# Kernel tuning notes

Measured on AMD Instinct MI355X. Metric: run time of the kernel, lower is better.

The kernel has to match this reference:

```python
import jax
import jax.numpy as jnp
from jax import lax
import numpy as np

D_MODEL = 1024
BATCH = 2
SEQ = 8192
DEPTH = 2

HEAD_DIM = 64
D_MIX = D_MODEL
FOX_HEADS = D_MIX // (4 * HEAD_DIM)
FOX_WIDTH = FOX_HEADS * HEAD_DIM
CONV_CH = D_MIX // 4
CONV_TAPS = 31
NSA_HEADS = D_MIX // (2 * HEAD_DIM)
NSA_WIDTH = NSA_HEADS * HEAD_DIM
NSA_KV_GROUPS = 2
NSA_HPG = NSA_HEADS // NSA_KV_GROUPS
NSA_KV_WIDTH = NSA_KV_GROUPS * HEAD_DIM
N_BRANCH = 3
CMP_LEN = 32
CMP_STRIDE = 16
CMP_HIDDEN = 256
SLC_LEN = 64
SLC_TOPK = 16
WINDOW = 512
Q_BLOCK = 128
ROPE_THETA = 500000.0
ROPE_DIM = HEAD_DIM // 4
EPS = 1e-6
NEG_INF = -1e30
FORCED_SCORE = 1e4
IN_SIZES = (FOX_WIDTH, FOX_WIDTH, FOX_WIDTH, FOX_HEADS, FOX_WIDTH,
            2 * CONV_CH, CONV_CH,
            NSA_WIDTH, NSA_KV_WIDTH, NSA_KV_WIDTH, NSA_KV_WIDTH, NSA_KV_WIDTH,
            NSA_KV_WIDTH, NSA_KV_WIDTH, NSA_HEADS * N_BRANCH, NSA_WIDTH)
D_IN = sum(IN_SIZES)


def rms_norm(x, g):
    xf = x.astype(jnp.float32)
    y = xf * lax.rsqrt(jnp.mean(xf * xf, axis=-1, keepdims=True) + EPS)
    return (y * g.astype(jnp.float32)).astype(x.dtype)


def masked_softmax(s, mask):
    s = jnp.where(mask, s.astype(jnp.float32), NEG_INF)
    return jnp.where(mask, jax.nn.softmax(s, axis=-1), 0.0)


def rope(x, pos):
    half = ROPE_DIM // 2
    inv = ROPE_THETA ** (-jnp.arange(0, ROPE_DIM, 2, dtype=jnp.float32) / ROPE_DIM)
    ang = pos.astype(jnp.float32)[:, None] * inv[None, :]
    cos = jnp.cos(ang)[None, :, None, :].astype(x.dtype)
    sin = jnp.sin(ang)[None, :, None, :].astype(x.dtype)
    x1, x2, rest = x[..., :half], x[..., half:ROPE_DIM], x[..., ROPE_DIM:]
    return jnp.concatenate([x1 * cos - x2 * sin, x1 * sin + x2 * cos, rest], axis=-1)


def fox_attention(q, k, v, f_logit):
    B, T, H, Dh = q.shape
    c = jnp.cumsum(jax.nn.log_sigmoid(f_logit.astype(jnp.float32)), axis=1)
    c = jnp.transpose(c, (0, 2, 1))
    scale = Dh ** -0.5
    kpos = jnp.arange(T)

    def block(i):
        qs = i * Q_BLOCK
        tq = qs + jnp.arange(Q_BLOCK)
        qb = lax.dynamic_slice_in_dim(q, qs, Q_BLOCK, axis=1)
        cb = lax.dynamic_slice_in_dim(c, qs, Q_BLOCK, axis=2)
        s = jnp.einsum('bqhd,bkhd->bhqk', qb, k).astype(jnp.float32) * scale
        s = s + cb[..., :, None] - c[:, :, None, :]
        p = masked_softmax(s, tq[:, None] >= kpos[None, :])
        return jnp.einsum('bhqk,bkhd->bqhd', p.astype(v.dtype), v)

    o = lax.map(block, jnp.arange(T // Q_BLOCK))
    return jnp.moveaxis(o, 0, 1).reshape(B, T, H * Dh)


def conformer_conv(u, conv_w, conv_b, ln_g, ln_b, w_pw):
    a, b = jnp.split(u, 2, axis=-1)
    y = a * jax.nn.sigmoid(b)
    C = y.shape[-1]
    y = lax.conv_general_dilated(
        y, conv_w[:, None, :].astype(y.dtype), window_strides=(1,),
        padding=[(CONV_TAPS - 1, 0)], dimension_numbers=('NWC', 'WIO', 'NWC'),
        feature_group_count=C) + conv_b
    yf = y.astype(jnp.float32)
    mu = jnp.mean(yf, axis=-1, keepdims=True)
    var = jnp.mean(jnp.square(yf - mu), axis=-1, keepdims=True)
    yn = ((yf - mu) * lax.rsqrt(var + EPS) * ln_g + ln_b).astype(y.dtype)
    return jax.nn.silu(yn) @ w_pw


def nsa_attention(q, kc, vc, ks, vs, kw, vw, gate_logit,
                  pe_k, pe_v, k_w1, k_w2, v_w1, v_w2):
    B, T, H, Dh = q.shape
    G = NSA_KV_GROUPS
    dt = q.dtype
    scale = Dh ** -0.5
    pos = jnp.arange(T)
    q = rope(q, pos)
    ks = rope(ks, pos)
    kw = rope(kw, pos)

    n_cmp = (T - CMP_LEN) // CMP_STRIDE + 1
    cmp_start = jnp.arange(n_cmp) * CMP_STRIDE
    cmp_end = cmp_start + CMP_LEN - 1
    cmp_idx = cmp_start[:, None] + jnp.arange(CMP_LEN)[None, :]

    def compress(x, pe, w1, w2):
        blk = x[:, cmp_idx] + pe[None, None, :, None, :]
        blk = jnp.transpose(blk, (0, 1, 3, 2, 4)).reshape(B, n_cmp, G, CMP_LEN * Dh)
        hid = jax.nn.gelu(jnp.einsum('bngi,ih->bngh', blk, w1))
        return jnp.einsum('bngh,ho->bngo', hid, w2)

    k_cmp = rope(compress(kc, pe_k, k_w1, k_w2), cmp_end)
    v_cmp = compress(vc, pe_v, v_w1, v_w2)

    n_slc = T // SLC_LEN
    k_sel = jnp.transpose(ks.reshape(B, n_slc, SLC_LEN, G, Dh), (0, 3, 1, 2, 4))
    v_sel = jnp.transpose(vs.reshape(B, n_slc, SLC_LEN, G, Dh), (0, 3, 1, 2, 4))
    slc_start = jnp.arange(n_slc) * SLC_LEN
    overlap = ((cmp_start[:, None] < slc_start[None, :] + SLC_LEN) &
               (cmp_end[:, None] >= slc_start[None, :])).astype(jnp.float32)
    topk = min(SLC_TOPK, n_slc)
    bi = jnp.arange(B)[:, None, None, None]
    gi = jnp.arange(G)[None, :, None, None]

    kw_p = jnp.pad(kw, ((0, 0), (WINDOW, 0), (0, 0), (0, 0)))
    vw_p = jnp.pad(vw, ((0, 0), (WINDOW, 0), (0, 0), (0, 0)))

    gates = jax.nn.sigmoid(gate_logit.astype(jnp.float32)).reshape(B, T, G, NSA_HPG, N_BRANCH)
    qg = q.reshape(B, T, G, NSA_HPG, Dh)

    def block(i):
        qs = i * Q_BLOCK
        tq = qs + jnp.arange(Q_BLOCK)
        qb = lax.dynamic_slice_in_dim(qg, qs, Q_BLOCK, axis=1)

        s = jnp.einsum('bqghd,bngd->bghqn', qb, k_cmp) * scale
        p_cmp = masked_softmax(s, cmp_end[None, :] <= tq[:, None])
        o_cmp = jnp.einsum('bghqn,bngd->bqghd', p_cmp.astype(dt), v_cmp)

        imp = jnp.einsum('bghqn,nj->bgqj', p_cmp, overlap)
        cur = tq // SLC_LEN
        j = jnp.arange(n_slc)[None, :]
        forced = (j == 0) | (j == cur[:, None]) | (j == cur[:, None] - 1)
        imp = jnp.where(forced, FORCED_SCORE,
                        jnp.where(slc_start[None, :] <= tq[:, None], imp, NEG_INF))
        _, idx = lax.top_k(imp, topk)
        k_g = k_sel[bi, gi, idx]
        v_g = v_sel[bi, gi, idx].reshape(B, G, Q_BLOCK, topk * SLC_LEN, Dh)
        s = jnp.einsum('bqghd,bgqksd->bghqks', qb, k_g) * scale
        s = s.reshape(B, G, NSA_HPG, Q_BLOCK, topk * SLC_LEN)
        key_pos = (idx[..., None] * SLC_LEN + jnp.arange(SLC_LEN)).reshape(
            B, G, 1, Q_BLOCK, topk * SLC_LEN)
        p_slc = masked_softmax(s, key_pos <= tq[:, None])
        o_slc = jnp.einsum('bghqm,bgqmd->bqghd', p_slc.astype(dt), v_g)

        kwb = lax.dynamic_slice_in_dim(kw_p, qs, WINDOW + Q_BLOCK, axis=1)
        vwb = lax.dynamic_slice_in_dim(vw_p, qs, WINDOW + Q_BLOCK, axis=1)
        sp = qs - WINDOW + jnp.arange(WINDOW + Q_BLOCK)
        wmask = ((sp[None, :] >= 0) & (sp[None, :] <= tq[:, None]) &
                 (tq[:, None] - sp[None, :] < WINDOW))
        s = jnp.einsum('bqghd,bkgd->bghqk', qb, kwb) * scale
        o_win = jnp.einsum('bghqk,bkgd->bqghd', masked_softmax(s, wmask).astype(dt), vwb)

        gb = lax.dynamic_slice_in_dim(gates, qs, Q_BLOCK, axis=1)
        o = gb[..., 0:1] * o_cmp + gb[..., 1:2] * o_slc + gb[..., 2:3] * o_win
        return o.astype(dt)

    o = lax.map(block, jnp.arange(T // Q_BLOCK))
    return jnp.moveaxis(o, 0, 1).reshape(B, T, H * Dh)


def hybrid_layer(x, norm_g, w_in, fox_b, conv_w, conv_b, conv_ln_g, conv_ln_b,
                 conv_pw, cmp_pe_k, cmp_pe_v, cmp_k_w1, cmp_k_w2, cmp_v_w1,
                 cmp_v_w2, w_out):
    B, T, _ = x.shape
    h = rms_norm(x, norm_g)
    z = h @ w_in
    split_points = np.cumsum(IN_SIZES)[:-1].tolist()
    (fq, fk, fv, ff, f_gate, glu_in, c_gate,
     nq, nkc, nvc, nks, nvs, nkw, nvw, n_gl, n_gate) = jnp.split(z, split_points, axis=-1)

    def heads(t, n):
        return t.reshape(B, T, n, HEAD_DIM)

    o_a = fox_attention(heads(fq, FOX_HEADS), heads(fk, FOX_HEADS),
                        heads(fv, FOX_HEADS), ff + fox_b) * jax.nn.silu(f_gate)
    o_b = conformer_conv(glu_in, conv_w, conv_b, conv_ln_g, conv_ln_b,
                         conv_pw) * jax.nn.silu(c_gate)
    o_c = nsa_attention(heads(nq, NSA_HEADS), heads(nkc, NSA_KV_GROUPS),
                        heads(nvc, NSA_KV_GROUPS), heads(nks, NSA_KV_GROUPS),
                        heads(nvs, NSA_KV_GROUPS), heads(nkw, NSA_KV_GROUPS),
                        heads(nvw, NSA_KV_GROUPS), n_gl, cmp_pe_k, cmp_pe_v,
                        cmp_k_w1, cmp_k_w2, cmp_v_w1, cmp_v_w2) * jax.nn.silu(n_gate)
    mixed = jnp.concatenate([o_a, o_b, o_c], axis=-1)
    return x + mixed @ w_out


def setup_inputs(seed: int = 0) -> dict:
    key = jax.random.key(seed)
    k = jax.random.split(key, 18)
    L = DEPTH

    def nrm(kk, shape, scale):
        return scale * jax.random.normal(kk, shape, jnp.float32)

    return {
        'x': nrm(k[0], (BATCH, SEQ, D_MODEL), 1.0),
        'norm_g': 1.0 + nrm(k[1], (L, D_MODEL), 0.02),
        'w_in': nrm(k[2], (L, D_MODEL, D_IN), D_MODEL ** -0.5),
        'fox_b': 3.0 + nrm(k[3], (L, FOX_HEADS), 0.5),
        'conv_w': nrm(k[4], (L, CONV_TAPS, CONV_CH), CONV_TAPS ** -0.5),
        'conv_b': nrm(k[5], (L, CONV_CH), 0.02),
        'conv_ln_g': 1.0 + nrm(k[6], (L, CONV_CH), 0.02),
        'conv_ln_b': nrm(k[7], (L, CONV_CH), 0.02),
        'conv_pw': nrm(k[8], (L, CONV_CH, CONV_CH), CONV_CH ** -0.5),
        'cmp_pe_k': nrm(k[9], (L, CMP_LEN, HEAD_DIM), 0.1),
        'cmp_pe_v': nrm(k[10], (L, CMP_LEN, HEAD_DIM), 0.1),
        'cmp_k_w1': nrm(k[11], (L, CMP_LEN * HEAD_DIM, CMP_HIDDEN), (CMP_LEN * HEAD_DIM) ** -0.5),
        'cmp_k_w2': nrm(k[12], (L, CMP_HIDDEN, HEAD_DIM), CMP_HIDDEN ** -0.5),
        'cmp_v_w1': nrm(k[13], (L, CMP_LEN * HEAD_DIM, CMP_HIDDEN), (CMP_LEN * HEAD_DIM) ** -0.5),
        'cmp_v_w2': nrm(k[14], (L, CMP_HIDDEN, HEAD_DIM), CMP_HIDDEN ** -0.5),
        'w_out': nrm(k[15], (L, D_MIX, D_MODEL), D_MIX ** -0.5),
        'final_g': 1.0 + nrm(k[16], (D_MODEL,), 0.02),
    }


def reference(x, norm_g, w_in, fox_b, conv_w, conv_b, conv_ln_g, conv_ln_b,
              conv_pw, cmp_pe_k, cmp_pe_v, cmp_k_w1, cmp_k_w2, cmp_v_w1,
              cmp_v_w2, w_out, final_g):
    for l in range(DEPTH):
        x = hybrid_layer(x, norm_g[l], w_in[l], fox_b[l], conv_w[l], conv_b[l],
                         conv_ln_g[l], conv_ln_b[l], conv_pw[l], cmp_pe_k[l],
                         cmp_pe_v[l], cmp_k_w1[l], cmp_k_w2[l], cmp_v_w1[l],
                         cmp_v_w2[l], w_out[l])
    return rms_norm(x, final_g)
```

## Files before the change

### kernel.hip

```cpp
#include <hip/hip_runtime.h>
#include <hip/hip_cooperative_groups.h>
#include <cstdio>
namespace cg = cooperative_groups;

#ifndef PROBE_REP
#define PROBE_REP 0
#endif
#ifndef EN_FOX
#define EN_FOX 1
#endif
#ifndef EN_NSA
#define EN_NSA 1
#endif

typedef unsigned short u16;
using bf16x8 = __attribute__((ext_vector_type(8))) short;
using f32x16 = __attribute__((ext_vector_type(16))) float;
using u32x4 = __attribute__((ext_vector_type(4))) unsigned;
using u32x2 = __attribute__((ext_vector_type(2))) unsigned;
using f32x4 = __attribute__((ext_vector_type(4))) float;
typedef __attribute__((ext_vector_type(2))) __bf16 bf2_t;
#define DI __device__ __forceinline__
#define EXP2(x) __builtin_amdgcn_exp2f(x)
#define MFMA(a, b, c) __builtin_amdgcn_mfma_f32_32x32x16_bf16((a), (b), (c), 0, 0, 0)

constexpr int T_ = 8192;
constexpr int BT = 16384;
constexpr int NPAD = 3712;
constexpr float LOG2E = 1.4426950408889634f;
constexpr int LDS_BYTES = 67584;

constexpr size_t SZ_WINT = (size_t)NPAD * 1024 * 2;
constexpr size_t OFF_WINT = 0;
constexpr size_t OFF_WOUTT = OFF_WINT + 2 * SZ_WINT;
constexpr size_t OFF_PWT = OFF_WOUTT + 2 * (size_t)1024 * 1024 * 2;
constexpr size_t OFF_W1T = OFF_PWT + 2 * (size_t)256 * 256 * 2;
constexpr size_t OFF_W2T = OFF_W1T + 4 * (size_t)256 * 2048 * 2;
constexpr size_t OFF_CBIAS = OFF_W2T + 4 * (size_t)128 * 256 * 2;
constexpr size_t OFF_ROPE = OFF_CBIAS + 4 * 256 * 4;
constexpr size_t OFF_H = OFF_ROPE + (size_t)8192 * 8 * 2 * 4;
constexpr size_t OFF_OSC = OFF_H;
constexpr size_t OFF_FQ = OFF_H + (size_t)BT * 1024 * 2;
constexpr size_t OFF_FK = OFF_FQ + (size_t)BT * 256 * 2;
constexpr size_t OFF_FVT = OFF_FK + (size_t)BT * 256 * 2;
constexpr size_t OFF_FLOG = OFF_FVT + (size_t)BT * 256 * 2;
constexpr size_t OFF_GATE = OFF_FLOG + (size_t)BT * 4 * 4;
constexpr size_t OFF_GLU = OFF_GATE + (size_t)BT * 1024 * 2;
constexpr size_t OFF_NQ = OFF_GLU + (size_t)BT * 512 * 2;
constexpr size_t OFF_KC = OFF_NQ + (size_t)BT * 512 * 2;
constexpr size_t SZ_KV = (size_t)BT * 128 * 2;
constexpr size_t OFF_VC = OFF_KC + SZ_KV;
constexpr size_t OFF_KS = OFF_VC + SZ_KV;
constexpr size_t OFF_VST = OFF_KS + SZ_KV;
constexpr size_t OFF_KW = OFF_VST + SZ_KV;
constexpr size_t OFF_VWT = OFF_KW + SZ_KV;
constexpr size_t OFF_NGL = OFF_VWT + SZ_KV;
constexpr size_t OFF_KCMP = OFF_NGL + (size_t)BT * 24 * 4;
constexpr size_t OFF_VCMPT = OFF_KCMP + (size_t)4 * 512 * 64 * 2;
constexpr size_t OFF_HID = OFF_VCMPT + (size_t)4 * 512 * 64 * 2;
constexpr size_t OFF_CONVA = OFF_HID + (size_t)32 * 128 * 256 * 2;
constexpr size_t OFF_MIXED = OFF_CONVA + (size_t)BT * 256 * 2;
constexpr size_t OFF_KN2 = OFF_MIXED + (size_t)BT * 1024 * 2;
constexpr size_t OFF_CNT = OFF_KN2 + 256;
constexpr size_t OFF_BAR = OFF_CNT + 256;
constexpr size_t OFF_WTAIL = OFF_BAR + 16384;
constexpr size_t WS_TOTAL = OFF_WTAIL + (size_t)2 * 32 * 1024 * 4;
static_assert(WS_TOTAL <= (size_t)256 * 1024 * 1024, "ws too large");

struct Params {
  const float* x; const float* norm_g; const float* w_in; const float* fox_b; const float* conv_w; const float* conv_b;
  const float* conv_ln_g; const float* conv_ln_b; const float* conv_pw; const float* cmp_pe_k; const float* cmp_pe_v;
  const float* cmp_k_w1; const float* cmp_k_w2; const float* cmp_v_w1; const float* cmp_v_w2; const float* w_out; const float* final_g;
  float* out; char* ws;
};

DI int ltid() { int t = threadIdx.x; asm volatile("" : "+v"(t)); return t; }
DI char* lptr(char* q) { int z = 0; asm volatile("" : "+s"(z)); return q + z; }
#define LDSP(T, a) ((__attribute__((address_space(3))) T*)(a))
DI int tl_of(int ni) { const int t = ltid(); return ((t >> 6) << 4) + 8 * ni + ((t & 31) >> 2); }
DI int h_of() { return (ltid() >> 5) & 1; }
DI u16 f2bf(float x) { __bf16 b = (__bf16)x; return __builtin_bit_cast(u16, b); }
DI unsigned pk2(float x, float y) { bf2_t v; v[0] = (__bf16)x; v[1] = (__bf16)y; return __builtin_bit_cast(unsigned, v); }
DI float bf2f(u16 v) { return __uint_as_float(((unsigned)v) << 16); }
DI float bflo(unsigned v) { return __uint_as_float(v << 16); }
DI float bfhi(unsigned v) { return __uint_as_float(v & 0xffff0000u); }
DI int vperm16(int t) { return (t & ~15) | (t & 3) | ((t & 4) << 1) | ((t & 8) >> 1); }
DI int crow(int reg, int h) { return (reg & 3) + 8 * (reg >> 2) + 4 * h; }
DI float siluf(float x) { return x / (1.f + __expf(-x)); }
DI float sigmf(float x) { return 1.f / (1.f + __expf(-x)); }
DI float geluf(float x) { return 0.5f * x * (1.f + tanhf(0.7978845608028654f * (x + 0.044715f * x * x * x))); }
DI int swz(int row, int chunk) { return row * 128 + ((chunk ^ ((row >> 1) & 7)) << 4); }
DI void zero_acc(f32x16 (&a)[2][2]) {
#pragma unroll
  for (int i = 0; i < 2; ++i)
#pragma unroll
    for (int j = 0; j < 2; ++j)
#pragma unroll
      for (int k = 0; k < 16; ++k) a[i][j][k] = 0.f;
}

DI int swz32(int row, int chunk) { return row * 64 + ((chunk ^ ((row >> 2) & 3)) << 4); }
template <bool SWAP>
DI void gemm_tile(const u16* __restrict__ A, long lda, const u16* __restrict__ B, long ldb, int K, unsigned lds, f32x16 (&acc)[2][2]) {
  const int tid = ltid(), lane = tid & 63, w = tid >> 6, wr = w >> 1, wc = w & 1, r = lane & 31, h = lane >> 5;
  zero_acc(acc);
  const int lrow = tid >> 2, lch = tid & 3;
  const u16* ga = A + (long)lrow * lda + lch * 8;
  const u16* gb = B + (long)lrow * ldb + lch * 8;
  const long a64 = 64 * lda, b64 = 64 * ldb;
  const int n2 = K >> 6;
  u32x4 a0[4], a1[4], b0[4], b1[4];
#define GLOAD(S, J) { S[0] = *(const u32x4*)(ga + (J) * 32); S[1] = *(const u32x4*)(ga + a64 + (J) * 32); S[2] = *(const u32x4*)(gb + (J) * 32); S[3] = *(const u32x4*)(gb + b64 + (J) * 32); }
#define SWRITE(S, OFF) { const unsigned bb = lds + (OFF); *LDSP(u32x4, bb + swz32(lrow, lch)) = S[0]; *LDSP(u32x4, bb + swz32(lrow + 64, lch)) = S[1]; \
                         *LDSP(u32x4, bb + 8192 + swz32(lrow, lch)) = S[2]; *LDSP(u32x4, bb + 8192 + swz32(lrow + 64, lch)) = S[3]; }
#define COMPUTE(OFF) { const unsigned As = lds + (OFF); const unsigned Bs = As + 8192; \
    _Pragma("unroll") for (int ks = 0; ks < 2; ++ks) { bf16x8 af[2], bf[2]; \
      _Pragma("unroll") for (int i = 0; i < 2; ++i) { af[i] = *LDSP(bf16x8, As + swz32(64 * wr + 32 * i + r, 2 * ks + h)); bf[i] = *LDSP(bf16x8, Bs + swz32(64 * wc + 32 * i + r, 2 * ks + h)); } \
      _Pragma("unroll") for (int mi = 0; mi < 2; ++mi) _Pragma("unroll") for (int ni = 0; ni < 2; ++ni) { \
        if (SWAP) acc[mi][ni] = MFMA(bf[ni], af[mi], acc[mi][ni]); else acc[mi][ni] = MFMA(af[mi], bf[ni], acc[mi][ni]); } } }
  GLOAD(a0, 0)
  GLOAD(a1, 1)
  if (n2 > 1) { GLOAD(b0, 2) GLOAD(b1, 3) }
  __syncthreads();
  SWRITE(a0, 0)
  SWRITE(a1, 16384)
  if (n2 > 2) { GLOAD(a0, 4) GLOAD(a1, 5) }
  __syncthreads();
  int t = 0;
  while (true) {
    COMPUTE(0)
    COMPUTE(16384)
    if (t + 1 < n2) { SWRITE(b0, 32768) SWRITE(b1, 49152) }
    if (t + 3 < n2) { GLOAD(b0, 2 * (t + 3)) GLOAD(b1, 2 * (t + 3) + 1) }
    __syncthreads();
    if (++t >= n2) break;
    COMPUTE(32768)
    COMPUTE(49152)
    if (t + 1 < n2) { SWRITE(a0, 0) SWRITE(a1, 16384) }
    if (t + 3 < n2) { GLOAD(a0, 2 * (t + 3)) GLOAD(a1, 2 * (t + 3) + 1) }
    __syncthreads();
    if (++t >= n2) break;
  }
#undef GLOAD
#undef SWRITE
#undef COMPUTE
}

DI int win_srccol(int n) {
  if (n < 768) return n;
  if (n < 3072) return n + 4;
  if (n < 3584) return n + 28;
  int i = n - 3584;
  if (i < 4) return 768 + i;
  if (i < 28) return 3076 + (i - 4);
  return -1;
}

DI void transpose_tile(const float* __restrict__ src, int ld, int K, int mapkind, int nsrc, u16* __restrict__ dst, int k0, int n0, unsigned lds) {
  const int tid = ltid(), j = tid & 63, i0 = tid >> 6;
  const int n = n0 + j;
  const int sc = mapkind ? win_srccol(n) : (n < nsrc ? n : -1);
  float v[16];
#pragma unroll
  for (int it = 0; it < 16; ++it) v[it] = (sc >= 0) ? src[(size_t)(k0 + i0 + 4 * it) * ld + sc] : 0.f;
  __syncthreads();
#pragma unroll
  for (int it = 0; it < 16; ++it) *LDSP(float, lds + 4 * ((i0 + 4 * it) * 65 + j)) = v[it];
  __syncthreads();
  const int jn = tid >> 2, kc = (tid & 3) * 16;
  u32x4 o0, o1;
#pragma unroll
  for (int e = 0; e < 4; ++e) {
    o0[e] = pk2(*LDSP(float, lds + 4 * ((kc + 2 * e) * 65 + jn)), *LDSP(float, lds + 4 * ((kc + 2 * e + 1) * 65 + jn)));
    o1[e] = pk2(*LDSP(float, lds + 4 * ((kc + 8 + 2 * e) * 65 + jn)), *LDSP(float, lds + 4 * ((kc + 8 + 2 * e + 1) * 65 + jn)));
  }
  u16* dp = dst + (size_t)(n0 + jn) * K + k0 + kc;
  *(u32x4*)dp = o0;
  *(u32x4*)(dp + 8) = o1;
}

constexpr int P0_PER_LAYER = 928 + 256 + 16 + 256 + 16;
DI void phase0_item(const Params& p, int idx, unsigned lds) {
  const int l = idx / P0_PER_LAYER;
  int r = idx % P0_PER_LAYER;
  char* ws = lptr(p.ws);
  if (r < 928) {
    transpose_tile(p.w_in + (size_t)l * 1024 * 3612, 3612, 1024, 1, 0, (u16*)(ws + OFF_WINT + l * SZ_WINT), (r % 16) * 64, (r / 16) * 64, lds);
    return;
  }
  r -= 928;
  if (r < 256) {
    transpose_tile(p.w_out + (size_t)l * 1024 * 1024, 1024, 1024, 0, 1024, (u16*)(ws + OFF_WOUTT) + (size_t)l * 1024 * 1024, (r % 16) * 64, (r / 16) * 64, lds);
    return;
  }
  r -= 256;
  if (r < 16) {
    transpose_tile(p.conv_pw + (size_t)l * 256 * 256, 256, 256, 0, 256, (u16*)(ws + OFF_PWT) + (size_t)l * 256 * 256, (r % 4) * 64, (r / 4) * 64, lds);
    return;
  }
  r -= 16;
  if (r < 256) {
    const int kv = r >> 7; r &= 127;
    const float* src = (kv ? p.cmp_v_w1 : p.cmp_k_w1) + (size_t)l * 2048 * 256;
    transpose_tile(src, 256, 2048, 0, 256, (u16*)(ws + OFF_W1T) + (size_t)(l * 2 + kv) * 256 * 2048, (r % 32) * 64, (r / 32) * 64, lds);
    return;
  }
  r -= 256;
  {
    const int kv = r >> 3; r &= 7;
    const float* src = (kv ? p.cmp_v_w2 : p.cmp_k_w2) + (size_t)l * 256 * 64;
    transpose_tile(src, 64, 256, 0, 64, (u16*)(ws + OFF_W2T) + (size_t)(l * 2 + kv) * 128 * 256, (r % 4) * 64, (r / 4) * 64, lds);
  }
}

DI void cbias_item(const Params& p, int item, unsigned lds) {
  const int idx = item >> 3, ng = item & 7;
  const int l = idx >> 1, kv = idx & 1;
  const float* pe = (kv ? p.cmp_pe_v : p.cmp_pe_k) + (size_t)l * 2048;
  const float* w1 = (kv ? p.cmp_v_w1 : p.cmp_k_w1) + (size_t)l * 2048 * 256;
  const int tid = ltid(), nn = tid & 31, ksl = tid >> 5;
  const int n = ng * 32 + nn;
  float s0 = 0.f, s1 = 0.f, s2 = 0.f, s3 = 0.f;
  const float* wp = w1 + (size_t)(ksl * 256) * 256 + n;
  const float* pp = pe + ksl * 256;
#pragma unroll 4
  for (int i = 0; i < 256; i += 4) {
    s0 = fmaf(pp[i], wp[(size_t)i * 256], s0);
    s1 = fmaf(pp[i + 1], wp[(size_t)(i + 1) * 256], s1);
    s2 = fmaf(pp[i + 2], wp[(size_t)(i + 2) * 256], s2);
    s3 = fmaf(pp[i + 3], wp[(size_t)(i + 3) * 256], s3);
  }
  __syncthreads();
  *LDSP(float, lds + 4 * tid) = (s0 + s1) + (s2 + s3);
  __syncthreads();
  if (tid < 32) {
    float t = 0.f;
#pragma unroll
    for (int k = 0; k < 8; ++k) t += *LDSP(float, lds + 4 * (k * 32 + tid));
    ((float*)(p.ws + OFF_CBIAS))[idx * 256 + n] = t;
  }
}

DI void rope_item(const Params& p, int idx) {
  const int e = idx * 256 + ltid();
  const int pos = e >> 3, i = e & 7;
  const float inv = powf(500000.0f, -(float)(2 * i) / 16.0f);
  const float ang = (float)pos * inv;
  float2 cs; cs.x = cosf(ang); cs.y = sinf(ang);
  ((float2*)(p.ws + OFF_ROPE))[e] = cs;
}

DI void wtail_item(const Params& p, int item) {
  const int l = item >> 5, j = item & 31;
  float* dst = (float*)(p.ws + OFF_WTAIL) + (size_t)item * 1024;
  const int tid = ltid();
  const int col = (j < 4) ? 768 + j : 3076 + (j - 4);
#pragma unroll
  for (int i = 0; i < 4; ++i) {
    const int k = tid + 256 * i;
    dst[k] = (j < 28) ? p.w_in[((size_t)l * 1024 + k) * 3612 + col] : 0.f;
  }
}

DI void norm_item(const float* __restrict__ src, const float* __restrict__ g, u16* dstb, float* dstf, int item,
                  const float* __restrict__ wt, const float* __restrict__ foxb, float* flog, float* ngl) {
  const int tid_ = ltid(); const int lane = tid_ & 63, w = tid_ >> 6;
  const int row = item * 4 + w;
  const float4* s4 = (const float4*)(src + (size_t)row * 1024);
  float4 v[4];
  float ss = 0.f;
#pragma unroll
  for (int i = 0; i < 4; ++i) { v[i] = s4[lane + 64 * i]; ss += v[i].x * v[i].x + v[i].y * v[i].y + v[i].z * v[i].z + v[i].w * v[i].w; }
#pragma unroll
  for (int o = 32; o > 0; o >>= 1) ss += __shfl_xor(ss, o);
  const float rs = rsqrtf(ss * (1.0f / 1024.0f) + 1e-6f);
#pragma unroll
  for (int i = 0; i < 4; ++i) {
    float4 gg = ((const float4*)g)[lane + 64 * i];
    float4 o = {v[i].x * rs * gg.x, v[i].y * rs * gg.y, v[i].z * rs * gg.z, v[i].w * rs * gg.w};
    v[i] = o;
    if (dstb) {
      u32x2 pk; pk[0] = pk2(o.x, o.y); pk[1] = pk2(o.z, o.w);
      *(u32x2*)(dstb + (size_t)row * 1024 + (lane + 64 * i) * 4) = pk;
    } else {
      ((float4*)(dstf + (size_t)row * 1024))[lane + 64 * i] = o;
    }
  }
  if (wt) {
    float a[32];
#pragma unroll
    for (int j = 0; j < 32; ++j) {
      float acc = 0.f;
      if (j < 28) {
#pragma unroll
        for (int i = 0; i < 4; ++i) {
          const float4 ww = ((const float4*)(wt + (size_t)j * 1024))[lane + 64 * i];
          acc = fmaf(v[i].x, ww.x, acc); acc = fmaf(v[i].y, ww.y, acc); acc = fmaf(v[i].z, ww.z, acc); acc = fmaf(v[i].w, ww.w, acc);
        }
      }
      a[j] = acc;
    }
#pragma unroll
    for (int t = 0; t < 16; ++t) { const bool up = (lane & 32) != 0; const float send = up ? a[t] : a[t + 16]; const float keep = up ? a[t + 16] : a[t]; a[t] = keep + __shfl_xor(send, 32); }
#pragma unroll
    for (int t = 0; t < 8; ++t) { const bool up = (lane & 16) != 0; const float send = up ? a[t] : a[t + 8]; const float keep = up ? a[t + 8] : a[t]; a[t] = keep + __shfl_xor(send, 16); }
#pragma unroll
    for (int t = 0; t < 4; ++t) { const bool up = (lane & 8) != 0; const float send = up ? a[t] : a[t + 4]; const float keep = up ? a[t + 4] : a[t]; a[t] = keep + __shfl_xor(send, 8); }
#pragma unroll
    for (int t = 0; t < 2; ++t) { const bool up = (lane & 4) != 0; const float send = up ? a[t] : a[t + 2]; const float keep = up ? a[t + 2] : a[t]; a[t] = keep + __shfl_xor(send, 4); }
    { const bool up = (lane & 2) != 0; const float send = up ? a[0] : a[1]; const float keep = up ? a[1] : a[0]; a[0] = keep + __shfl_xor(send, 2); }
    a[0] += __shfl_xor(a[0], 1);
    const int col = lane >> 1;
    if ((lane & 1) == 0) {
      const float val = a[0];
      if (col < 4) {
        const float xx = val + foxb[col];
        flog[(size_t)row * 4 + col] = fminf(xx, 0.f) - __logf(1.f + __expf(-fabsf(xx)));
      } else if (col < 28) {
        ngl[(size_t)row * 24 + (col - 4)] = sigmf(val);
      }
    }
  }
}

DI void gemm1_item(const Params& p, int l, int item, unsigned lds) {
  const int mt = item / 29, nt = item % 29;
  const int m0 = mt * 128;
  char* ws = lptr(p.ws);
  const u16* A = (const u16*)(ws + OFF_H) + (size_t)m0 * 1024;
  const u16* B = (const u16*)(ws + OFF_WINT + l * SZ_WINT) + (size_t)nt * 128 * 1024;
  const bool swap = (nt == 4 || nt == 5 || nt == 21 || nt == 23);
  f32x16 acc[2][2];
  if (swap) gemm_tile<true>(A, 1024, B, 1024, 1024, lds, acc);
  else gemm_tile<false>(A, 1024, B, 1024, 1024, lds, acc);
  const int tid = ltid(), lane = tid & 63, w = tid >> 6, wr = w >> 1, wc = w & 1, r = lane & 31, h = lane >> 5;
  const int b = m0 >> 13, t0 = m0 & 8191;
  if (swap) {
    u16* base;
    if (nt == 4 || nt == 5) { const int head = (nt - 4) * 2 + wc; base = (u16*)(ws + OFF_FVT) + (size_t)(b * 4 + head) * 64 * T_; }
    else if (nt == 21) base = (u16*)(ws + OFF_VST) + (size_t)(b * 2 + wc) * 64 * T_;
    else base = (u16*)(ws + OFF_VWT) + (size_t)(b * 2 + wc) * 64 * T_;
#pragma unroll
    for (int mi = 0; mi < 2; ++mi)
#pragma unroll
      for (int ni = 0; ni < 2; ++ni)
#pragma unroll
        for (int reg = 0; reg < 16; ++reg) {
          const int d = 32 * ni + crow(reg, h);
          const int t = vperm16(t0 + 64 * wr + 32 * mi + r);
          base[(size_t)d * T_ + t] = f2bf(acc[mi][ni][reg]);
        }
    return;
  }
  if (nt < 4 || nt == 18 || nt == 19 || nt == 20 || nt == 22 || (nt >= 14 && nt <= 17)) {
    u16* base; long rstride; float scale = 1.f; bool rope = false;
    if (nt < 2) { base = (u16*)(ws + OFF_FQ) + ((size_t)(b * 4 + nt * 2 + wc) * T_ + t0) * 64; rstride = 64; scale = 0.125f; }
    else if (nt < 4) { base = (u16*)(ws + OFF_FK) + ((size_t)(b * 4 + (nt - 2) * 2 + wc) * T_ + t0) * 64; rstride = 64; }
    else if (nt >= 14 && nt <= 17) {
      const int head8 = (nt - 14) * 2 + wc, g = head8 >> 2, hh = head8 & 3;
      base = (u16*)(ws + OFF_NQ) + (((size_t)(b * 2 + g) * T_ + t0) * 4 + hh) * 64; rstride = 256; scale = 0.125f; rope = true;
    } else {
      const size_t off = (nt == 18) ? OFF_KC : (nt == 19) ? OFF_VC : (nt == 20) ? OFF_KS : OFF_KW;
      base = (u16*)(ws + off) + ((size_t)(b * 2 + wc) * T_ + t0) * 64; rstride = 64; rope = (nt == 20 || nt == 22);
    }
    const float2* rt = (const float2*)(ws + OFF_ROPE);
    if (nt == 2 || nt == 3) {
      float mxn = 0.f;
#pragma unroll
      for (int mi = 0; mi < 2; ++mi)
#pragma unroll
        for (int reg = 0; reg < 16; ++reg) {
          const float a0 = bf2f(f2bf(acc[mi][0][reg])), a1 = bf2f(f2bf(acc[mi][1][reg]));
          float ss = a0 * a0 + a1 * a1;
          ss += __shfl_xor(ss, 1); ss += __shfl_xor(ss, 2); ss += __shfl_xor(ss, 4); ss += __shfl_xor(ss, 8); ss += __shfl_xor(ss, 16);
          mxn = fmaxf(mxn, ss);
        }
      mxn = fmaxf(mxn, __shfl_xor(mxn, 32));
      if (lane == 0) atomicMax((unsigned*)(ws + OFF_KN2) + l * 8 + b * 4 + (nt - 2) * 2 + wc, __float_as_uint(mxn));
    }
#pragma unroll
    for (int mi = 0; mi < 2; ++mi)
#pragma unroll
      for (int ni = 0; ni < 2; ++ni)
#pragma unroll
        for (int reg = 0; reg < 16; ++reg) {
          const int row = 64 * wr + 32 * mi + crow(reg, h);
          float v = acc[mi][ni][reg];
          if (ni == 0 && rope) {
            const float pv = __shfl_xor(v, 8);
            if (r < 16) {
              const float2 cs = rt[(t0 + row) * 8 + (r & 7)];
              v = (r & 8) ? (pv * cs.y + v * cs.x) : (v * cs.x - pv * cs.y);
            }
          }
          base[(size_t)row * rstride + 32 * ni + r] = f2bf(v * scale);
        }
    return;
  }
  if (nt == 28) {
    float* flog = (float*)(ws + OFF_FLOG);
    float* ngl = (float*)(ws + OFF_NGL);
    if (wc == 0) {
      const int col = r;
      const float fb = (col < 4) ? p.fox_b[l * 4 + col] : 0.f;
#pragma unroll
      for (int mi = 0; mi < 2; ++mi)
#pragma unroll
        for (int reg = 0; reg < 16; ++reg) {
          const int m = m0 + 64 * wr + 32 * mi + crow(reg, h);
          const float v = acc[mi][0][reg];
          if (col < 4) {
            const float xx = v + fb;
            flog[(size_t)m * 4 + col] = fminf(xx, 0.f) - __logf(1.f + __expf(-fabsf(xx)));
          } else if (col < 28) {
            ngl[(size_t)m * 24 + (col - 4)] = sigmf(v);
          }
        }
    }
    return;
  }
  {
    u16* base; int ld; bool silu = true;
    if (nt == 6 || nt == 7) { base = (u16*)(ws + OFF_GATE) + (nt - 6) * 128; ld = 1024; }
    else if (nt >= 8 && nt <= 11) { base = (u16*)(ws + OFF_GLU) + (nt - 8) * 128; ld = 512; silu = false; }
    else if (nt == 12 || nt == 13) { base = (u16*)(ws + OFF_GATE) + 256 + (nt - 12) * 128; ld = 1024; }
    else { base = (u16*)(ws + OFF_GATE) + 512 + (nt - 24) * 128; ld = 1024; }
#pragma unroll
    for (int mi = 0; mi < 2; ++mi)
#pragma unroll
      for (int ni = 0; ni < 2; ++ni)
#pragma unroll
        for (int reg = 0; reg < 16; ++reg) {
          const int m = m0 + 64 * wr + 32 * mi + crow(reg, h);
          float v = acc[mi][ni][reg];
          if (silu) v = siluf(v);
          base[(size_t)m * ld + 64 * wc + 32 * ni + r] = f2bf(v);
        }
  }
}

DI void tail_item(const Params& p, int l, int mt) {
  char* ws = lptr(p.ws);
  const int tid = ltid(), lane = tid & 63, w = tid >> 6, r = lane & 31, h = lane >> 5;
  const int m0 = mt * 128;
  const u16* ap = (const u16*)(ws + OFF_H) + (size_t)(m0 + 32 * w + r) * 1024 + 8 * h;
  const u16* bp = (const u16*)(ws + OFF_WINT + l * SZ_WINT) + (size_t)(3584 + r) * 1024 + 8 * h;
  f32x16 acc0, acc1;
#pragma unroll
  for (int k = 0; k < 16; ++k) { acc0[k] = 0.f; acc1[k] = 0.f; }
  for (int kb = 0; kb < 8; ++kb) {
    bf16x8 af[8], bf[8];
#pragma unroll
    for (int ks = 0; ks < 8; ++ks) { af[ks] = *(const bf16x8*)(ap + (kb * 8 + ks) * 16); bf[ks] = *(const bf16x8*)(bp + (kb * 8 + ks) * 16); }
#pragma unroll
    for (int ks = 0; ks < 8; ks += 2) { acc0 = MFMA(af[ks], bf[ks], acc0); acc1 = MFMA(af[ks + 1], bf[ks + 1], acc1); }
  }
  float* flog = (float*)(ws + OFF_FLOG);
  float* ngl = (float*)(ws + OFF_NGL);
  const int col = r;
  const float fb = (col < 4) ? p.fox_b[l * 4 + col] : 0.f;
#pragma unroll
  for (int reg = 0; reg < 16; ++reg) {
    const int m = m0 + 32 * w + crow(reg, h);
    const float v = acc0[reg] + acc1[reg];
    if (col < 4) {
      const float xx = v + fb;
      flog[(size_t)m * 4 + col] = fminf(xx, 0.f) - __logf(1.f + __expf(-fabsf(xx)));
    } else if (col < 28) {
      ngl[(size_t)m * 24 + (col - 4)] = sigmf(v);
    }
  }
}

DI void gemm2_item(const Params& p, int l, int item, unsigned lds) {
  const int mt = item >> 3, nt = item & 7;
  const int m0 = mt * 128, n0 = nt * 128;
  char* ws = lptr(p.ws);
  const u16* A = (const u16*)(ws + OFF_MIXED) + (size_t)m0 * 1024;
  const u16* B = (const u16*)(ws + OFF_WOUTT) + (size_t)l * 1024 * 1024 + (size_t)n0 * 1024;
  f32x16 acc[2][2];
  gemm_tile<false>(A, 1024, B, 1024, 1024, lds, acc);
  const int tid = ltid(), lane = tid & 63, w = tid >> 6, wr = w >> 1, wc = w & 1, r = lane & 31, h = lane >> 5;
  const float* res = (l == 0) ? p.x : p.out;
#pragma unroll
  for (int mi = 0; mi < 2; ++mi)
#pragma unroll
    for (int ni = 0; ni < 2; ++ni)
#pragma unroll
      for (int reg = 0; reg < 16; ++reg) {
        const size_t idx = (size_t)(m0 + 64 * wr + 32 * mi + crow(reg, h)) * 1024 + n0 + 64 * wc + 32 * ni + r;
        p.out[idx] = res[idx] + acc[mi][ni][reg];
      }
}

DI void conv_item(const Params& p, int l, int item, unsigned lds) {
  char* ws = lptr(p.ws);
  const int m0 = item * 64, t0 = m0 & 8191;
  const int tid = ltid(), lane = tid & 63, w = tid >> 6;
  const u16* glu = (const u16*)(ws + OFF_GLU);
  const unsigned at = lds + 32768;
  {
    f32x4 wt[31];
    const float* cw = p.conv_w + (size_t)l * 31 * 256 + lane * 4;
#pragma unroll
    for (int k = 0; k < 31; ++k) wt[k] = *(const f32x4*)(cw + k * 256);
    const float4 cb = *(const float4*)(p.conv_b + l * 256 + lane * 4);
    const float4 lg = *(const float4*)(p.conv_ln_g + l * 256 + lane * 4);
    const float4 lb = *(const float4*)(p.conv_ln_b + l * 256 + lane * 4);
    for (int sub = 0; sub < 2; ++sub) {
      const int ts = t0 + 32 * sub;
      __syncthreads();
      {
        const int c8 = (tid & 31) * 8, rsub = tid >> 5;
#pragma unroll
        for (int pb = 0; pb < 8; pb += 4) {
          u32x4 av[4], bv[4];
#pragma unroll
          for (int q = 0; q < 4; ++q) {
            const int i = (pb + q) * 8 + rsub;
            int t = ts - 30 + i; if (t < 0) t = 0; if (t > T_ - 1) t = T_ - 1;
            const size_t m = (size_t)(m0 - t0 + t);
            av[q] = *(const u32x4*)(glu + m * 512 + c8);
            bv[q] = *(const u32x4*)(glu + m * 512 + 256 + c8);
          }
#pragma unroll
          for (int q = 0; q < 4; ++q) {
            const int i = (pb + q) * 8 + rsub;
            const bool ok = (ts - 30 + i) >= 0;
            u32x4 yv;
#pragma unroll
            for (int e = 0; e < 4; ++e) {
              const unsigned y = pk2(bflo(av[q][e]) * sigmf(bflo(bv[q][e])), bfhi(av[q][e]) * sigmf(bfhi(bv[q][e])));
              yv[e] = ok ? y : 0u;
            }
            if (i < 62) *LDSP(u32x4, lds + i * 512 + c8 * 2) = yv;
          }
        }
      }
      __syncthreads();
#pragma unroll 2
      for (int j = 0; j < 8; ++j) {
        const int tt = 8 * w + j;
        float4 o = cb;
#pragma unroll
        for (int k = 0; k < 31; ++k) {
          const u32x2 yy = *LDSP(u32x2, lds + (tt + k) * 512 + lane * 8);
          o.x = fmaf(wt[k][0], bflo(yy[0]), o.x);
          o.y = fmaf(wt[k][1], bfhi(yy[0]), o.y);
          o.z = fmaf(wt[k][2], bflo(yy[1]), o.z);
          o.w = fmaf(wt[k][3], bfhi(yy[1]), o.w);
        }
        float s = o.x + o.y + o.z + o.w;
#pragma unroll
        for (int of = 32; of > 0; of >>= 1) s += __shfl_xor(s, of);
        const float mu = s * (1.f / 256.f);
        const float dx = o.x - mu, dy = o.y - mu, dz = o.z - mu, dw = o.w - mu;
        float vs = dx * dx + dy * dy + dz * dz + dw * dw;
#pragma unroll
        for (int of = 32; of > 0; of >>= 1) vs += __shfl_xor(vs, of);
        const float rs = rsqrtf(vs * (1.f / 256.f) + 1e-6f);
        const float y0 = siluf(dx * rs * lg.x + lb.x), y1 = siluf(dy * rs * lg.y + lb.y);
        const float y2 = siluf(dz * rs * lg.z + lb.z), y3 = siluf(dw * rs * lg.w + lb.w);
        u32x2 pk; pk[0] = pk2(y0, y1); pk[1] = pk2(y2, y3);
        const int row = 32 * sub + tt;
        *LDSP(u32x2, at + row * 512 + (((lane >> 1) ^ (row & 15)) << 4) + 8 * (lane & 1)) = pk;
      }
    }
  }
  __syncthreads();
  const int r = lane & 31, h = lane >> 5;
  const u16* pw = (const u16*)(ws + OFF_PWT) + (size_t)l * 65536 + (size_t)(64 * w + r) * 256 + 8 * h;
  f32x16 acc[2][2];
  zero_acc(acc);
#pragma unroll
  for (int kb = 0; kb < 2; ++kb) {
    bf16x8 bfr[8][2];
#pragma unroll
    for (int ks = 0; ks < 8; ++ks)
#pragma unroll
      for (int ni = 0; ni < 2; ++ni) bfr[ks][ni] = *(const bf16x8*)(pw + (size_t)ni * 32 * 256 + (kb * 8 + ks) * 16);
#pragma unroll
    for (int ks = 0; ks < 8; ++ks) {
      const int kk = kb * 8 + ks;
      bf16x8 af[2];
#pragma unroll
      for (int mi = 0; mi < 2; ++mi) { const int row = 32 * mi + r; af[mi] = *LDSP(bf16x8, at + row * 512 + (((2 * kk + h) ^ (row & 15)) << 4)); }
#pragma unroll
      for (int mi = 0; mi < 2; ++mi)
#pragma unroll
        for (int ni = 0; ni < 2; ++ni) acc[mi][ni] = MFMA(af[mi], bfr[ks][ni], acc[mi][ni]);
    }
  }
  const u16* gate = (const u16*)(ws + OFF_GATE);
  u16* mixed = (u16*)(ws + OFF_MIXED);
#pragma unroll
  for (int mi = 0; mi < 2; ++mi)
#pragma unroll
    for (int ni = 0; ni < 2; ++ni)
#pragma unroll
      for (int reg = 0; reg < 16; ++reg) {
        const size_t idx = (size_t)(m0 + 32 * mi + crow(reg, h)) * 1024 + 256 + 64 * w + 32 * ni + r;
        mixed[idx] = f2bf(acc[mi][ni][reg] * bf2f(gate[idx]));
      }
}

DI void compress_item(const Params& p, int l, int item64, unsigned lds) {
  char* ws = lptr(p.ws);
  const int nh = item64 & 1, item = item64 >> 1;
  const int mtile = item & 3, kv = (item >> 2) & 1, bg = item >> 3;
  const u16* src = (const u16*)(ws + (kv ? OFF_VC : OFF_KC)) + ((size_t)bg * T_ + (size_t)16 * 128 * mtile) * 64;
  const u16* w1t = (const u16*)(ws + OFF_W1T) + (size_t)(l * 2 + kv) * 256 * 2048;
  const u16* w2t = (const u16*)(ws + OFF_W2T) + (size_t)(l * 2 + kv) * 128 * 256;
  const float* bias = (const float*)(ws + OFF_CBIAS) + (l * 2 + kv) * 256;
  u16* hid = (u16*)(ws + OFF_HID) + (size_t)item * 128 * 256;
  const int tid = ltid(), lane = tid & 63, w = tid >> 6, wr = w >> 1, wc = w & 1, r = lane & 31, h = lane >> 5;
  {
    f32x16 acc[2][2];
    gemm_tile<false>(src, 1024, w1t + (size_t)nh * 128 * 2048, 2048, 2048, lds, acc);
#pragma unroll
    for (int ni = 0; ni < 2; ++ni) {
      const int col = nh * 128 + 64 * wc + 32 * ni + r;
      const float bb = bias[col];
#pragma unroll
      for (int mi = 0; mi < 2; ++mi)
#pragma unroll
        for (int reg = 0; reg < 16; ++reg) {
          const int row = 64 * wr + 32 * mi + crow(reg, h);
          hid[(size_t)row * 256 + col] = f2bf(geluf(acc[mi][ni][reg] + bb));
        }
    }
  }
  __threadfence();
  __syncthreads();
  if (tid == 0) {
    const int old = atomicAdd((int*)(ws + OFF_CNT) + l * 32 + item, 1);
    *LDSP(int, lds) = old;
  }
  __syncthreads();
  const int arrived = *LDSP(int, lds);
  if (arrived == 0) return;
  __threadfence();
  f32x16 acc[2][2];
  if (kv == 0) {
    gemm_tile<false>(hid, 256, w2t, 256, 256, lds, acc);
    if (wc == 0) {
// ... 553 lines not shown
#undef IMP_HALF
  }
  {
    const int tok = tid >> 3, sub = tid & 7;
    unsigned word;
    if (c < 16) {
      word = 0xffffu;
    } else {
      unsigned key[16];
      word = 0;
#pragma unroll
      for (int i = 0; i < 16; ++i) {
        const int j = 16 * sub + i;
        const float v = *LDSP(float, imp + 4 * (tok * 128 + j));
        const bool cand = (j >= 1) && (j <= c - 2);
        key[i] = cand ? (__float_as_uint(v) + 1u) : 0u;
        if (j == 0 || j == c || j == c - 1) word |= (1u << i);
      }
      unsigned thr = 0;
      for (int bit = 30; bit >= 0; --bit) {
        const unsigned cd = thr | (1u << bit);
        int cnt = 0;
#pragma unroll
        for (int i = 0; i < 16; ++i) cnt += (key[i] >= cd) ? 1 : 0;
        cnt += dpp_xor1i(cnt);
        cnt += dpp_xor2i(cnt);
        cnt += dpp_hmi(cnt);
        if (cnt >= 13) thr = cd;
      }
      int gt = 0, eq = 0;
#pragma unroll
      for (int i = 0; i < 16; ++i) { gt += (key[i] > thr) ? 1 : 0; eq += (key[i] == thr) ? 1 : 0; }
      int gtt = gt; gtt += dpp_xor1i(gtt); gtt += dpp_xor2i(gtt); gtt += dpp_hmi(gtt);
      int eqb = 0;
#pragma unroll
      for (int k = 0; k < 7; ++k) { const int ek = __shfl(eq, (lane & ~7) + k); if (sub > k) eqb += ek; }
      int need = 13 - gtt - eqb;
#pragma unroll
      for (int i = 0; i < 16; ++i) {
        if (key[i] > thr) word |= (1u << i);
        else if (key[i] == thr && thr != 0u) { if (need > 0) word |= (1u << i); --need; }
      }
    }
    *LDSP(u16, selw + 16 * tok + 2 * sub) = (u16)word;
  }
  __syncthreads();
  {
    const u16* kb = (const u16*)(ws + OFF_KS) + (size_t)bg * T_ * 64;
    const u16* vb = (const u16*)(ws + OFF_VST) + (size_t)bg * 64 * T_;
    zero_acc(ot); m[0] = m[1] = -1e20f; ls[0] = ls[1] = 0.f;
    tile_pipeline(c + 1, lds,
      [&](TileRegs& t, int j) __attribute__((always_inline)) { tile_gload(t, kb + (size_t)j * 64 * 64, 64, vb + (size_t)j * 64, T_); },
      [&](int j, unsigned Ks) __attribute__((always_inline)) {
        const bool selb = ((*LDSP(unsigned, selw + 16 * tl32() + 4 * (j >> 5)) >> (j & 31)) & 1u) != 0u;
        if (j == c) {
          attn_step1<1>(QB, Ks, ot, m, ls, toff + tl32() - 4 * h_of(), true, LOG2E, j == 0);
        } else {
          if (__builtin_amdgcn_ballot_w64(selb) != 0ull) attn_step1<3>(QB, Ks, ot, m, ls, 0, selb, LOG2E, j == 0);
        }
        if (PROBE_REP == 7) attn_step1<3>(QB, Ks, ot, m, ls, 0, false, LOG2E, false);
      });
    nsa_accum32(p, osum, ot, ls[0], b, g, tbase, 1, false);
    nsa_store32(p, osum, b, g, tbase);
  }
}

#define XB_TMO      128
#define XB_XCNT(j)  (256  + 64 * (j))
#define XB_XSUB(j)  (1280 + 64 * (j))
#define XB_XGEN(j)  (2304 + 64 * (j))
#define XB_TOP      3328
#define XB_TOPGEN   3392
#define XCD_BAR_WORDS 3456
#define XB_SPIN_CAP (1u << 18)
#define LAS __attribute__((address_space(3)))

__device__ __forceinline__ unsigned xb_ld(unsigned* p)              { return __hip_atomic_load(p, __ATOMIC_RELAXED, __HIP_MEMORY_SCOPE_AGENT); }
__device__ __forceinline__ unsigned xb_add(unsigned* p, unsigned v) { return __hip_atomic_fetch_add(p, v, __ATOMIC_RELAXED, __HIP_MEMORY_SCOPE_AGENT); }
__device__ __forceinline__ unsigned xb_xcc_id() { return (unsigned)__builtin_amdgcn_s_getreg((3 << 11) | 20) & 0xFu; }
#define XB_SPIN(cond, bar) do { unsigned _sp = 0; while (cond) { __builtin_amdgcn_s_sleep(1); \
    if ((++_sp & 255u) == 0u) { if (xb_ld(&(bar)[XB_TMO])) break; if (_sp > XB_SPIN_CAP) { atomicAdd(&(bar)[XB_TMO], 1u); break; } } } } while (0)

struct XcdBarrier {
    unsigned* bar; unsigned x;
    volatile LAS unsigned* st;
};

__device__ __forceinline__ XcdBarrier xcd_barrier_post(unsigned* bar, volatile LAS unsigned* st) {
    XcdBarrier b; b.bar = bar; b.x = xb_xcc_id(); b.st = st;
    if (threadIdx.x == 0) (void)xb_add(&bar[XB_XCNT(b.x)], 1u);
    return b;
}
__device__ __forceinline__ void xcd_barrier_complete(unsigned* bar, unsigned x, unsigned& nloc, unsigned& nx) {
    const unsigned G = gridDim.x * gridDim.y * gridDim.z;
    unsigned sum, cnt, mine, sp = 0u;
    for (;;) {
        sum = 0u; cnt = 0u; mine = 0u;
#pragma unroll
        for (unsigned j = 0; j < 16; ++j) { const unsigned c = xb_ld(&bar[XB_XCNT(j)]); sum += c; cnt += (c > 0u) ? 1u : 0u; mine = (j == x) ? c : mine; }
        if (sum == G) break;
        __builtin_amdgcn_s_sleep(1);
        if ((++sp & 255u) == 0u) { if (xb_ld(&bar[XB_TMO])) break; if (sp > XB_SPIN_CAP) { atomicAdd(&bar[XB_TMO], 1u); break; } }
    }
    nloc = mine > 0u ? mine : 1u; nx = cnt > 0u ? cnt : 1u;
}

__device__ __forceinline__ void xcd_barrier(const XcdBarrier& b) {
    asm volatile("s_waitcnt vmcnt(0)" ::: "memory");
    __syncthreads();
    if (threadIdx.x == 0) {
        unsigned* bar = b.bar;
        __builtin_amdgcn_s_waitcnt(0);
        unsigned nloc = b.st[0], nx = b.st[1];
        if (nloc == 0u) { xcd_barrier_complete(bar, b.x, nloc, nx); b.st[0] = nloc; b.st[1] = nx; }
        const unsigned old = xb_add(&bar[XB_XSUB(b.x)], 1u);
        const unsigned gen = old / nloc;
        if (old + 1u == (gen + 1u) * nloc) {
            __builtin_amdgcn_fence(__ATOMIC_RELEASE, "agent");
            asm volatile("s_waitcnt vmcnt(0)" ::: "memory");
            const unsigned og = xb_add(&bar[XB_TOP], 1u);
            const unsigned tg = og / nx;
            if (og + 1u == (tg + 1u) * nx) xb_add(&bar[XB_TOPGEN], 1u);
            else XB_SPIN(xb_ld(&bar[XB_TOPGEN]) == tg, bar);
            __builtin_amdgcn_fence(__ATOMIC_ACQUIRE, "agent");
            xb_add(&bar[XB_XGEN(b.x)], 1u);
            asm volatile("s_waitcnt vmcnt(0)" ::: "memory");
        } else {
            XB_SPIN(xb_ld(&bar[XB_XGEN(b.x)]) == gen, bar);
            __builtin_amdgcn_fence(__ATOMIC_ACQUIRE, "agent");
            asm volatile("s_waitcnt vmcnt(0)" ::: "memory");
        }
    }
    __syncthreads();
}


__global__ void __launch_bounds__(256, 2) fwd_megakernel(Params p) {
  cg::grid_group grid = cg::this_grid();
  __shared__ __attribute__((aligned(16))) char lds_arr[LDS_BYTES];
  const unsigned lds = (unsigned)(size_t)lds_arr;
  if (threadIdx.x < 16) *LDSP(unsigned, lds + 67520 + 4 * threadIdx.x) = 0u;
  __syncthreads();
  const XcdBarrier xb = xcd_barrier_post((unsigned*)(p.ws + OFF_BAR), (volatile LAS unsigned*)(lds + 67520));
#define GSYNC() xcd_barrier(xb)
  if (gridDim.x == 0x7fffffffu) grid.sync();
  const int G = gridDim.x, bid = blockIdx.x;
  for (int whole = 0; whole < (PROBE_REP == 6 ? 2 : 1); ++whole) {
  if (whole) GSYNC();
  for (int rep0 = 0; rep0 < (PROBE_REP == 4 ? 2 : 1); ++rep0) {
  for (int i = bid; i < 2 * P0_PER_LAYER; i += G) phase0_item(p, i, lds);
  for (int i = G - 1 - bid; i < 32; i += G) cbias_item(p, i, lds);
  if (bid == 0 && threadIdx.x < 128) ((unsigned*)(p.ws + OFF_KN2))[threadIdx.x] = 0u;
  for (int i = bid; i < 256; i += G) rope_item(p, i);
  for (int i = bid; i < BT / 4; i += G) norm_item(p.x, p.norm_g, (u16*)(p.ws + OFF_H), nullptr, i, nullptr, nullptr, nullptr, nullptr);
  }
  GSYNC();
  for (int l = 0; l < 2; ++l) {
    for (int rep = 0; rep < (PROBE_REP == 1 ? 2 : 1); ++rep) {
    if (rep) GSYNC();
    if (G == 512 && false) {
      const int xcd = bid & 7, lb = bid >> 3, y = xcd >> 1;
      for (int k = lb; k < 448; k += 64) {
        int mt, nt;
        if ((xcd & 1) == 0) {
          if (k < 256) { mt = k >> 2; nt = 7 * y + (k & 3); } else { const int k2 = k - 256; mt = 64 + k2 / 3; nt = 7 * y + k2 % 3; }
        } else {
          if (k < 192) { mt = k / 3; nt = 7 * y + 4 + k % 3; } else { const int k2 = k - 192; mt = 64 + (k2 >> 2); nt = 7 * y + 3 + (k2 & 3); }
        }
        gemm1_item(p, l, mt * 29 + nt, lds);
      }
    } else {
      for (int i = bid; i < 128 * 28; i += G) gemm1_item(p, l, (i / 28) * 29 + (i % 28), lds);
    }
    for (int i = bid; i < 128; i += G) tail_item(p, l, i);
    }
    GSYNC();
    {
      int i = bid;
      unsigned* qctr = (unsigned*)(p.ws + OFF_BAR) + 3600 + 64 * l;
      while (i < 64 + 512 + 256 + 1024) {
        if (i < 64) {
          compress_item(p, l, i, lds);
        } else if (i < 576) {
          fox_item(p, l, i - 64, lds);
        } else if (i < 832) {
          conv_item(p, l, i - 576, lds);
        } else {
          nsa_item32(p, l, i - 832, lds);
        }
        __syncthreads();
        if (threadIdx.x == 0) *LDSP(unsigned, lds + 67536) = (unsigned)G + __hip_atomic_fetch_add(qctr, 1u, __ATOMIC_RELAXED, __HIP_MEMORY_SCOPE_AGENT);
        __syncthreads();
        i = (int)*LDSP(unsigned, lds + 67536);
      }
    }
    GSYNC();
    if (G == 512) {
      const int xcd = bid & 7, lb = bid >> 3;
      for (int k = lb; k < 128; k += 64) gemm2_item(p, l, xcd * 128 + k, lds);
    } else {
      for (int i = bid; i < 1024; i += G) gemm2_item(p, l, i, lds);
    }
    GSYNC();
    if (l == 0) for (int i = bid; i < BT / 4; i += G) norm_item(p.out, p.norm_g + 1024, (u16*)(p.ws + OFF_H), nullptr, i, nullptr, nullptr, nullptr, nullptr);
    else for (int i = bid; i < BT / 4; i += G) norm_item(p.out, p.final_g, nullptr, p.out, i, nullptr, nullptr, nullptr, nullptr);
    if (l == 0) GSYNC();
  }
  }
}

__global__ void zero_mixed(unsigned* m, size_t n) {
  size_t i = (size_t)blockIdx.x * blockDim.x + threadIdx.x;
  if (i < n) m[i] = 0;
}

extern "C" void kernel_launch(void* const* d_in, const int* in_sizes, int n_in, void* d_out,
                              int out_size, void* d_ws, size_t ws_size, hipStream_t stream) {
  static int grid_blocks = 0;
  if (!grid_blocks) {
    int dev = 0, cus = 0, per_cu = 0;
    (void)hipGetDevice(&dev);
    (void)hipDeviceGetAttribute(&cus, hipDeviceAttributeMultiprocessorCount, dev);
    (void)hipOccupancyMaxActiveBlocksPerMultiprocessor(&per_cu, fwd_megakernel, 256, 0);
    if (per_cu > 2) per_cu = 2;
    if (per_cu < 1) per_cu = 1;
    grid_blocks = cus * per_cu;
  }
  Params p{};
  p.x = (const float*)d_in[0]; p.norm_g = (const float*)d_in[1]; p.w_in = (const float*)d_in[2]; p.fox_b = (const float*)d_in[3];
  p.conv_w = (const float*)d_in[4]; p.conv_b = (const float*)d_in[5]; p.conv_ln_g = (const float*)d_in[6]; p.conv_ln_b = (const float*)d_in[7];
  p.conv_pw = (const float*)d_in[8]; p.cmp_pe_k = (const float*)d_in[9]; p.cmp_pe_v = (const float*)d_in[10];
  p.cmp_k_w1 = (const float*)d_in[11]; p.cmp_k_w2 = (const float*)d_in[12]; p.cmp_v_w1 = (const float*)d_in[13]; p.cmp_v_w2 = (const float*)d_in[14];
  p.w_out = (const float*)d_in[15]; p.final_g = (const float*)d_in[16];
  p.out = (float*)d_out; p.ws = (char*)d_ws;
#if !(EN_FOX && EN_NSA)
  {
    size_t n = (size_t)BT * 1024 / 2;
    zero_mixed<<<(unsigned)((n + 255) / 256), 256, 0, stream>>>((unsigned*)((char*)d_ws + OFF_MIXED), n);
  }
#endif
  (void)hipMemsetAsync((char*)d_ws + OFF_BAR, 0, 16384, stream);
  void* args[] = {&p};
  hipError_t e = hipLaunchCooperativeKernel((void*)fwd_megakernel, dim3(grid_blocks), dim3(256), args, 0, stream);
  if (e != hipSuccess) fprintf(stderr, "cooperative launch failed: %s (grid %d)\n", hipGetErrorString(e), grid_blocks);
}
```

Before: 1.473 ms.

## Fuse layer-1 RMSNorm into gemm2 epilogue and defer scaling into gemm1

The out-projection epilogue for layer 0 now writes the un-normalized, gain-scaled bf16 activations straight into the H buffer and atomically accumulates per-row sums of squares. Layer 1's input GEMM then applies the per-row rsqrt scale to its accumulators, which removes a separate normalization pass and one grid-wide barrier. gemm2 switches to the transposed tile layout so each lane holds a row and residual loads and stores become float4. The trade-off is float atomics on the row sums, which can make results non-deterministic, plus extra rsqrt work in every gemm1 epilogue.

```diff
diff --git a/kernel.hip b/kernel.hip
--- a/kernel.hip
+++ b/kernel.hip
@@ -64,7 +64,8 @@
 constexpr size_t OFF_CNT = OFF_KN2 + 256;
 constexpr size_t OFF_BAR = OFF_CNT + 256;
 constexpr size_t OFF_WTAIL = OFF_BAR + 16384;
-constexpr size_t WS_TOTAL = OFF_WTAIL + (size_t)2 * 32 * 1024 * 4;
+constexpr size_t OFF_ROWSS = OFF_WTAIL + (size_t)2 * 32 * 1024 * 4;
+constexpr size_t WS_TOTAL = OFF_ROWSS + (size_t)BT * 4;
 static_assert(WS_TOTAL <= (size_t)256 * 1024 * 1024, "ws too large");
 
 struct Params {
@@ -335,6 +336,25 @@
   else gemm_tile<false>(A, 1024, B, 1024, 1024, lds, acc);
   const int tid = ltid(), lane = tid & 63, w = tid >> 6, wr = w >> 1, wc = w & 1, r = lane & 31, h = lane >> 5;
   const int b = m0 >> 13, t0 = m0 & 8191;
+  if (l == 1) {
+    const float* rowss = (const float*)(ws + OFF_ROWSS);
+#pragma unroll
+    for (int mi = 0; mi < 2; ++mi) {
+      if (swap) {
+        const float rs = rsqrtf(rowss[m0 + 64 * wr + 32 * mi + r] * (1.0f / 1024.0f) + 1e-6f);
+#pragma unroll
+        for (int ni = 0; ni < 2; ++ni)
+#pragma unroll
+          for (int reg = 0; reg < 16; ++reg) acc[mi][ni][reg] *= rs;
+      } else {
+#pragma unroll
+        for (int reg = 0; reg < 16; ++reg) {
+          const float rs = rsqrtf(rowss[m0 + 64 * wr + 32 * mi + crow(reg, h)] * (1.0f / 1024.0f) + 1e-6f);
+          acc[mi][0][reg] *= rs; acc[mi][1][reg] *= rs;
+        }
+      }
+    }
+  }
   if (swap) {
     u16* base;
     if (nt == 4 || nt == 5) { const int head = (nt - 4) * 2 + wc; base = (u16*)(ws + OFF_FVT) + (size_t)(b * 4 + head) * 64 * T_; }
@@ -462,7 +482,8 @@
 #pragma unroll
   for (int reg = 0; reg < 16; ++reg) {
     const int m = m0 + 32 * w + crow(reg, h);
-    const float v = acc0[reg] + acc1[reg];
+    float v = acc0[reg] + acc1[reg];
+    if (l == 1) v *= rsqrtf(((const float*)(ws + OFF_ROWSS))[m] * (1.0f / 1024.0f) + 1e-6f);
     if (col < 4) {
       const float xx = v + fb;
       flog[(size_t)m * 4 + col] = fminf(xx, 0.f) - __logf(1.f + __expf(-fabsf(xx)));
@@ -479,18 +500,36 @@
   const u16* A = (const u16*)(ws + OFF_MIXED) + (size_t)m0 * 1024;
   const u16* B = (const u16*)(ws + OFF_WOUTT) + (size_t)l * 1024 * 1024 + (size_t)n0 * 1024;
   f32x16 acc[2][2];
-  gemm_tile<false>(A, 1024, B, 1024, 1024, lds, acc);
+  gemm_tile<true>(A, 1024, B, 1024, 1024, lds, acc);
   const int tid = ltid(), lane = tid & 63, w = tid >> 6, wr = w >> 1, wc = w & 1, r = lane & 31, h = lane >> 5;
   const float* res = (l == 0) ? p.x : p.out;
-#pragma unroll
-  for (int mi = 0; mi < 2; ++mi)
+  u16* hb = (u16*)(ws + OFF_H);
+  float* rowss = (float*)(ws + OFF_ROWSS);
+#pragma unroll
+  for (int mi = 0; mi < 2; ++mi) {
+    const int m = m0 + 64 * wr + 32 * mi + r;
+    float ssq = 0.f;
 #pragma unroll
     for (int ni = 0; ni < 2; ++ni)
 #pragma unroll
-      for (int reg = 0; reg < 16; ++reg) {
-        const size_t idx = (size_t)(m0 + 64 * wr + 32 * mi + crow(reg, h)) * 1024 + n0 + 64 * wc + 32 * ni + r;
-        p.out[idx] = res[idx] + acc[mi][ni][reg];
-      }
+      for (int g4 = 0; g4 < 4; ++g4) {
+        const int c0 = n0 + 64 * wc + 32 * ni + 8 * g4 + 4 * h;
+        const size_t idx = (size_t)m * 1024 + c0;
+        const float4 rv = *(const float4*)(res + idx);
+        float4 v = {rv.x + acc[mi][ni][4 * g4], rv.y + acc[mi][ni][4 * g4 + 1], rv.z + acc[mi][ni][4 * g4 + 2], rv.w + acc[mi][ni][4 * g4 + 3]};
+        *(float4*)(p.out + idx) = v;
+        if (l == 0) {
+          const float4 gv = *(const float4*)(p.norm_g + 1024 + c0);
+          u32x2 o; o[0] = pk2(v.x * gv.x, v.y * gv.y); o[1] = pk2(v.z * gv.z, v.w * gv.w);
+          *(u32x2*)(hb + idx) = o;
+          ssq = fmaf(v.x, v.x, ssq); ssq = fmaf(v.y, v.y, ssq); ssq = fmaf(v.z, v.z, ssq); ssq = fmaf(v.w, v.w, ssq);
+        }
+      }
+    if (l == 0) {
+      ssq += __shfl_xor(ssq, 32);
+      if (h == 0) unsafeAtomicAdd(rowss + m, ssq);
+    }
+  }
 }
 
 DI void conv_item(const Params& p, int l, int item, unsigned lds) {
@@ -1350,6 +1389,7 @@
   for (int i = G - 1 - bid; i < 32; i += G) cbias_item(p, i, lds);
   if (bid == 0 && threadIdx.x < 128) ((unsigned*)(p.ws + OFF_KN2))[threadIdx.x] = 0u;
   for (int i = bid; i < 256; i += G) rope_item(p, i);
+  for (int i = bid * 256 + (int)threadIdx.x; i < BT; i += G * 256) ((float*)(p.ws + OFF_ROWSS))[i] = 0.f;
   for (int i = bid; i < BT / 4; i += G) norm_item(p.x, p.norm_g, (u16*)(p.ws + OFF_H), nullptr, i, nullptr, nullptr, nullptr, nullptr);
   }
   GSYNC();
@@ -1400,9 +1440,7 @@
       for (int i = bid; i < 1024; i += G) gemm2_item(p, l, i, lds);
     }
     GSYNC();
-    if (l == 0) for (int i = bid; i < BT / 4; i += G) norm_item(p.out, p.norm_g + 1024, (u16*)(p.ws + OFF_H), nullptr, i, nullptr, nullptr, nullptr, nullptr);
-    else for (int i = bid; i < BT / 4; i += G) norm_item(p.out, p.final_g, nullptr, p.out, i, nullptr, nullptr, nullptr, nullptr);
-    if (l == 0) GSYNC();
+    if (l == 1) for (int i = bid; i < BT / 4; i += G) norm_item(p.out, p.final_g, nullptr, p.out, i, nullptr, nullptr, nullptr, nullptr);
   }
   }
 }
```

Measured after the change: 1.423 ms. -3.4%, faster.
